# Optimization experiments

Hardware: AMD Instinct MI355X
Metric: run time of the kernel (lower is better)

The kernel has to match this reference:

```python
import jax, jax.numpy as jnp
from jax import lax

D_MODEL = 1024
BATCH = 16
SEQ = 2048
DEPTH = 2
DEC_BATCH = 8
DEC_SEQ = 32
PAST_LEN = 2048

CHUNK = 64
W_ATTN = D_MODEL // 4
W_CONV = D_MODEL // 4
W_GMLP = D_MODEL // 4
W_POOL = D_MODEL // 4
MIX_WIDTH = W_ATTN + W_CONV + W_GMLP + W_POOL
HEAD_DIM = 64
N_Q_HEADS = W_ATTN // HEAD_DIM
N_KV_HEADS = 2
Q_PER_KV = N_Q_HEADS // N_KV_HEADS
KV_WIDTH = N_KV_HEADS * HEAD_DIM
WINDOW = 128
WINDOW_CHUNKS = WINDOW // CHUNK
ROPE_THETA = 500000.0
ROT_DIM = HEAD_DIM // 4
CONV_WIDTH = 3
GMLP_CHUNK = 128
GMLP_GROUPS = 4
GMLP_GROUP_DIM = W_GMLP // GMLP_GROUPS
POOL_WINDOWS = (2, 4, 8, 16)
POOL_GROUP_DIM = W_POOL // len(POOL_WINDOWS)
POOL_HIST = max(POOL_WINDOWS) - 1
D_FF = 2816
FFN_CONV_WIDTH = 3
NORM_EPS = 1e-6
PROJ_WIDTH = W_ATTN + 2 * KV_WIDTH + 3 * W_CONV + 2 * W_GMLP + W_POOL


def split_points():
    sizes = (W_ATTN, KV_WIDTH, KV_WIDTH, W_CONV, W_CONV, W_CONV, W_GMLP, W_GMLP, W_POOL)
    pts, acc = [], 0
    for s in sizes[:-1]:
        acc += s
        pts.append(acc)
    return pts


def rmsnorm(x, g):
    xf = x.astype(jnp.float32)
    y = xf * lax.rsqrt(jnp.mean(xf * xf, axis=-1, keepdims=True) + NORM_EPS)
    return (y * g.astype(jnp.float32)).astype(x.dtype)


def layernorm(x, g, b):
    xf = x.astype(jnp.float32)
    mu = jnp.mean(xf, axis=-1, keepdims=True)
    var = jnp.mean(jnp.square(xf - mu), axis=-1, keepdims=True)
    y = (xf - mu) * lax.rsqrt(var + NORM_EPS) * g.astype(jnp.float32) + b.astype(jnp.float32)
    return y.astype(x.dtype)


def partial_rope(x, pos):
    half = ROT_DIM // 2
    inv_freq = jnp.power(jnp.float32(ROPE_THETA), -jnp.arange(half, dtype=jnp.float32) * (2.0 / ROT_DIM))
    ang = pos.astype(jnp.float32)[:, None] * inv_freq[None, :]
    cos = jnp.cos(ang)[None, :, None, :]
    sin = jnp.sin(ang)[None, :, None, :]
    xf = x.astype(jnp.float32)
    x1 = xf[..., :half]
    x2 = xf[..., half:ROT_DIM]
    out = jnp.concatenate([x1 * cos - x2 * sin, x2 * cos + x1 * sin, xf[..., ROT_DIM:]], axis=-1)
    return out.astype(x.dtype)


def sink_attention(q, k, v, sink, mask):
    s = jnp.einsum('...qkrd,...skd->...krqs', q, k).astype(jnp.float32) * (HEAD_DIM ** -0.5)
    if mask is not None:
        s = jnp.where(mask, s, -jnp.inf)
    sk = sink.astype(jnp.float32)[:, :, None, None]
    m = jnp.maximum(jnp.max(s, axis=-1, keepdims=True), sk)
    p = jnp.exp(s - m)
    w = p / (jnp.sum(p, axis=-1, keepdims=True) + jnp.exp(sk - m))
    return jnp.einsum('...krqs,...skd->...qkrd', w.astype(v.dtype), v)


def window_attention_prompt(q, k, v, sink):
    bsz, t_len = q.shape[:2]
    nc = t_len // CHUNK
    pad = WINDOW_CHUNKS * CHUNK
    kp = jnp.pad(k, ((0, 0), (pad, 0), (0, 0), (0, 0)))
    vp = jnp.pad(v, ((0, 0), (pad, 0), (0, 0), (0, 0)))
    band = [(j * CHUNK, j * CHUNK + t_len) for j in range(WINDOW_CHUNKS + 1)]
    kb = jnp.concatenate([kp[:, a:b].reshape(bsz, nc, CHUNK, N_KV_HEADS, HEAD_DIM) for a, b in band], axis=2)
    vb = jnp.concatenate([vp[:, a:b].reshape(bsz, nc, CHUNK, N_KV_HEADS, HEAD_DIM) for a, b in band], axis=2)
    key_pos = (jnp.arange(nc)[:, None] - WINDOW_CHUNKS) * CHUNK + jnp.arange((WINDOW_CHUNKS + 1) * CHUNK)[None, :]
    mask = (key_pos >= 0)[:, None, None, None, :]
    qb = q.reshape(bsz, nc, CHUNK, N_KV_HEADS, Q_PER_KV, HEAD_DIM)
    o = sink_attention(qb, kb, vb, sink.reshape(N_KV_HEADS, Q_PER_KV), mask)
    return o.reshape(bsz, t_len, W_ATTN)


def window_attention_sample(q, k, v, k_past, v_past, sink):
    bsz, t_len = q.shape[:2]
    kk = jnp.concatenate([k_past, k], axis=1)
    vv = jnp.concatenate([v_past, v], axis=1)
    qb = q.reshape(bsz, t_len, N_KV_HEADS, Q_PER_KV, HEAD_DIM)
    o = sink_attention(qb, kk, vv, sink.reshape(N_KV_HEADS, Q_PER_KV), None)
    return o.reshape(bsz, t_len, W_ATTN)


def causal_dwconv(x, past, w):
    width = w.shape[0]
    t_len = x.shape[1]
    ext = jnp.concatenate([past, x], axis=1)
    y = ext[:, 0:t_len] * w[0]
    for j in range(1, width):
        y = y + ext[:, j:j + t_len] * w[j]
    return y, ext[:, -(width - 1):]


def spatial_gating(u, v, ln_g, ln_b, w_s, b_s, first_chunk):
    u = jax.nn.gelu(u)
    v = layernorm(jax.nn.gelu(v), ln_g, ln_b)
    bsz, t_len, _ = v.shape
    ii = jnp.arange(GMLP_CHUNK)
    mask = (ii[None, :] // CHUNK) <= (ii[:, None] // CHUNK)
    wm = jnp.where(mask[None], w_s, jnp.zeros_like(w_s))
    if first_chunk:
        vb = v.reshape(bsz, t_len, GMLP_GROUPS, GMLP_GROUP_DIM)
        s = jnp.einsum('gij,bjgd->bigd', wm[:, :t_len, :t_len], vb) + b_s[:, :t_len].T[None, :, :, None]
    else:
        nc = t_len // GMLP_CHUNK
        vb = v.reshape(bsz, nc, GMLP_CHUNK, GMLP_GROUPS, GMLP_GROUP_DIM)
        s = jnp.einsum('gij,bcjgd->bcigd', wm, vb) + b_s.T[None, None, :, :, None]
    return u * s.reshape(bsz, t_len, W_GMLP), v


def multiscale_pool(p, past, pos0, w_pool, scale):
    bsz, t_len, _ = p.shape
    ext_in = jnp.concatenate([past, p], axis=1)
    ext = ext_in.astype(jnp.float32)
    cs = jnp.concatenate([jnp.zeros((bsz, 1, W_POOL), jnp.float32), jnp.cumsum(ext, axis=1)], axis=1)
    pos = pos0 + jnp.arange(t_len)
    outs = []
    for g, win in enumerate(POOL_WINDOWS):
        sl = slice(g * POOL_GROUP_DIM, (g + 1) * POOL_GROUP_DIM)
        wsum = cs[:, POOL_HIST + 1:POOL_HIST + 1 + t_len, sl] - cs[:, POOL_HIST + 1 - win:POOL_HIST + 1 - win + t_len, sl]
        cnt = jnp.minimum(pos + 1, win).astype(jnp.float32)[None, :, None]
        outs.append(wsum / cnt - ext[:, POOL_HIST:, sl])
    pooled = jnp.stack(outs, axis=2).astype(p.dtype)
    mixed = jnp.einsum('btgc,gcd->btgd', pooled, w_pool).reshape(bsz, t_len, W_POOL)
    return mixed * scale, ext_in[:, -POOL_HIST:]


def trunk_layer(x, lp, pos0, past):
    bsz, t_len, _ = x.shape
    h = rmsnorm(x, lp['g_mix'])
    z = h @ lp['w_in']
    q, k, v, c_b, c_c, c_h, g_u, g_v, p_in = jnp.split(z, split_points(), axis=-1)
    pos = pos0 + jnp.arange(t_len)
    q = partial_rope(q.reshape(bsz, t_len, N_Q_HEADS, HEAD_DIM), pos)
    k = partial_rope(k.reshape(bsz, t_len, N_KV_HEADS, HEAD_DIM), pos)
    v = v.reshape(bsz, t_len, N_KV_HEADS, HEAD_DIM)
    if past is None:
        o_attn = window_attention_prompt(q, k, v, lp['sink'])
        k_state, v_state = k[:, -WINDOW:], v[:, -WINDOW:]
        conv_past = jnp.zeros((bsz, CONV_WIDTH - 1, W_CONV), x.dtype)
        pool_past = jnp.zeros((bsz, POOL_HIST, W_POOL), x.dtype)
        ffn_past = jnp.zeros((bsz, FFN_CONV_WIDTH - 1, 2 * D_FF), x.dtype)
    else:
        k_past, v_past, conv_past, pool_past, ffn_past = past
        o_attn = window_attention_sample(q, k, v, k_past, v_past, lp['sink'])
        k_state, v_state = k, v
    zc, conv_state = causal_dwconv(c_c * c_h, conv_past, lp['conv_w'])
    o_conv = c_b * zc
    o_gmlp, gmlp_rows = spatial_gating(g_u, g_v, lp['gmlp_ln_g'], lp['gmlp_ln_b'], lp['gmlp_w'], lp['gmlp_b'], past is not None)
    o_pool, pool_state = multiscale_pool(p_in, pool_past, pos0, lp['pool_w'], lp['pool_scale'])
    x = x + jnp.concatenate([o_attn, o_conv, o_gmlp, o_pool], axis=-1) @ lp['w_out']
    up = rmsnorm(x, lp['g_ffn']) @ lp['w_up']
    up, ffn_state = causal_dwconv(up, ffn_past, lp['ffn_conv_w'])
    gate, val = jnp.split(up, 2, axis=-1)
    x = x + (jax.nn.silu(gate) * val) @ lp['w_down']
    return x, (k_state, v_state, conv_state, pool_state, ffn_state, gmlp_rows)


def setup_inputs(seed: int = 0) -> dict:
    key = jax.random.key(seed)
    ks = jax.random.split(key, 24)
    f32 = jnp.float32

    def nrm(k, shape, s):
        return jax.random.normal(k, shape, f32) * s

    return {
        'x_prompt': nrm(ks[0], (BATCH, SEQ, D_MODEL), 1.0),
        'x_sample': nrm(ks[1], (DEC_BATCH, DEC_SEQ, D_MODEL), 1.0),
        'cache_attn_k': nrm(ks[2], (DEC_BATCH, DEPTH, WINDOW, N_KV_HEADS, HEAD_DIM), 1.0),
        'cache_attn_v': nrm(ks[3], (DEC_BATCH, DEPTH, WINDOW, N_KV_HEADS, HEAD_DIM), 1.0),
        'state_conv': nrm(ks[4], (DEC_BATCH, DEPTH, CONV_WIDTH - 1, W_CONV), 1.0),
        'state_pool': nrm(ks[5], (DEC_BATCH, DEPTH, POOL_HIST, W_POOL), 1.0),
        'state_ffn_conv': nrm(ks[6], (DEC_BATCH, DEPTH, FFN_CONV_WIDTH - 1, 2 * D_FF), 1.0),
        'g_mix': 1.0 + nrm(ks[7], (DEPTH, D_MODEL), 0.01),
        'w_in': nrm(ks[8], (DEPTH, D_MODEL, PROJ_WIDTH), D_MODEL ** -0.5),
        'attn_sink': nrm(ks[9], (DEPTH, N_Q_HEADS), 0.5),
        'conv_w': nrm(ks[10], (DEPTH, CONV_WIDTH, W_CONV), CONV_WIDTH ** -0.5),
        'gmlp_ln_g': 1.0 + nrm(ks[11], (DEPTH, W_GMLP), 0.01),
        'gmlp_ln_b': nrm(ks[12], (DEPTH, W_GMLP), 0.01),
        'gmlp_w': nrm(ks[13], (DEPTH, GMLP_GROUPS, GMLP_CHUNK, GMLP_CHUNK), GMLP_CHUNK ** -0.5),
        'gmlp_b': nrm(ks[14], (DEPTH, GMLP_GROUPS, GMLP_CHUNK), 0.01),
        'pool_w': nrm(ks[15], (DEPTH, len(POOL_WINDOWS), POOL_GROUP_DIM, POOL_GROUP_DIM), POOL_GROUP_DIM ** -0.5),
        'pool_scale': 1.0 + nrm(ks[16], (DEPTH, W_POOL), 0.01),
        'w_out': nrm(ks[17], (DEPTH, MIX_WIDTH, D_MODEL), MIX_WIDTH ** -0.5),
        'g_ffn': 1.0 + nrm(ks[18], (DEPTH, D_MODEL), 0.01),
        'w_up': nrm(ks[19], (DEPTH, D_MODEL, 2 * D_FF), D_MODEL ** -0.5),
        'ffn_conv_w': nrm(ks[20], (DEPTH, FFN_CONV_WIDTH, 2 * D_FF), FFN_CONV_WIDTH ** -0.5),
        'w_down': nrm(ks[21], (DEPTH, D_FF, D_MODEL), D_FF ** -0.5),
        'g_final': 1.0 + nrm(ks[22], (D_MODEL,), 0.01),
    }


def reference(x_prompt, x_sample, cache_attn_k, cache_attn_v, state_conv, state_pool, state_ffn_conv,
              g_mix, w_in, attn_sink, conv_w, gmlp_ln_g, gmlp_ln_b, gmlp_w, gmlp_b, pool_w, pool_scale,
              w_out, g_ffn, w_up, ffn_conv_w, w_down, g_final):
    def run(x, pos0, pasts):
        per_layer = []
        for l in range(DEPTH):
            lp = {'g_mix': g_mix[l], 'w_in': w_in[l], 'sink': attn_sink[l], 'conv_w': conv_w[l],
                  'gmlp_ln_g': gmlp_ln_g[l], 'gmlp_ln_b': gmlp_ln_b[l], 'gmlp_w': gmlp_w[l], 'gmlp_b': gmlp_b[l],
                  'pool_w': pool_w[l], 'pool_scale': pool_scale[l], 'w_out': w_out[l], 'g_ffn': g_ffn[l],
                  'w_up': w_up[l], 'ffn_conv_w': ffn_conv_w[l], 'w_down': w_down[l]}
            past = None if pasts is None else tuple(a[:, l] for a in pasts)
            x, st = trunk_layer(x, lp, pos0, past)
            per_layer.append(st)
        states = [jnp.stack([st[i] for st in per_layer], axis=1) for i in range(6)]
        return rmsnorm(x, g_final), states
# ... rest of the reference not shown
```

## Files before the change

### kernel.hip

```cpp
#include <hip/hip_runtime.h>
#include <cstdio>
#include <cstdint>

constexpr int DM = 1024, NB = 16, SEQ = 2048, MP = NB * SEQ, SB = 8, ST = 32, MS = SB * ST, MT = MP + MS;
constexpr int NPROJ = 2048, DFF = 2816, NUP = 2 * DFF, WIN = 128;
constexpr float EPS = 1e-6f;
constexpr int ZQ = 0, ZK = 256, ZV = 384, ZCB = 512, ZCC = 768, ZCH = 1024, ZGU = 1280, ZGV = 1536, ZPI = 1792;
constexpr size_t O_YP = 0, O_YS = 33554432, O_PK = 33816576, O_PV = 34340864, O_PC = 34865152, O_PP = 34881536, O_PF = 35004416,
                 O_SK = 35364864, O_SV = 35430400, O_SC = 35495936, O_SP = 35504128, O_SF = 35565568, O_SG = 35745792, O_END = 35876864;

__device__ __forceinline__ int lane_id() { int l; asm volatile("v_mbcnt_lo_u32_b32 %0, -1, 0\n\tv_mbcnt_hi_u32_b32 %0, -1, %0" : "=v"(l)); return l; }
namespace pg8 {
#define PG8_LAS __attribute__((address_space(3)))
typedef unsigned short bf16_t;
typedef short bf16x8 __attribute__((ext_vector_type(8)));
typedef float f32x4 __attribute__((ext_vector_type(4)));
typedef unsigned u32x4 __attribute__((ext_vector_type(4)));
constexpr int BM = 256, BK = 64, HALF = 128, HTB = HALF * BK * 2, STAGE_BYTES = 8 * HTB, NXCD = 8, WGM = 8;

__host__ __device__ __forceinline__ int lds_byte(int r, int c) { const int st = (r >> 4) * 2 + (c >> 5), rr = r & 15, cc = c & 31, ob = rr * 64 + cc * 2; return st * 1024 + (ob ^ (((ob >> 9) & 1) << 5)); }
__host__ __device__ __forceinline__ void stage_rc(int b, int& R, int& C) { const int st = b / 1024, sb = b % 1024, swz = sb ^ (((sb >> 9) & 1) << 5); R = (st >> 1) * 16 + swz / 64; C = (st & 1) * 32 + (swz % 64) / 2; }
__host__ __device__ __forceinline__ int perm32(int rho) { const int n = rho >> 4, i = rho & 15; return 8 * (i >> 2) + 4 * n + (i & 3); }

struct Unit { int pm, pn; };
struct Gemm { const bf16_t* A; const bf16_t* Bt; int M, N, K, lda; };

struct StaticOrder {
    int nM, nN, nwg, G, c;
    __host__ __device__ void init(int M, int N, int G_, int c_) { nM = M / BM; nN = N / BM; nwg = nM * nN; G = G_; c = c_; }
    __host__ __device__ bool next(int i, Unit& u) const {
        const long L = (long)i * G + c; if (L >= nwg) return false;
        int wgid = (int)L; { const int q = nwg / NXCD, r = nwg % NXCD, xcd = wgid % NXCD, off = wgid / NXCD; wgid = (xcd < r ? xcd * (q + 1) : r * (q + 1) + (xcd - r) * q) + off; }
        const int nig = WGM * nN, gid = wgid / nig, fm = gid * WGM, gsz = (nM - fm) < WGM ? (nM - fm) : WGM;
        u.pm = fm + ((wgid % nig) % gsz); u.pn = (wgid % nig) / gsz; return true;
    }
};

__device__ __forceinline__ unsigned cvt_pk_bf16(float lo, float hi) { unsigned r; asm volatile("v_cvt_pk_bf16_f32 %0, %1, %2" : "=v"(r) : "v"(lo), "v"(hi)); return r; }

template <class Epi, bool ALIGN_EPI, bool SP2>
__device__ __forceinline__ void gemm_phase(PG8_LAS unsigned char* lds, const Gemm g, const StaticOrder& S, const Epi& E, int wid_s) {
    const int lane = lane_id(); const int wid = wid_s, tid = wid * 64 + lane, wr = wid >> 2, wc = wid & 3, fr = lane & 15, fq = lane >> 4;
    const int K = g.K, nt = K / BK, lda = g.lda;
    unsigned voffA[2], voffB[2];
#pragma unroll
    for (int i = 0; i < 2; ++i) { int R, C; stage_rc(tid * 16 + i * 8192, R, C); const int Rb = Epi::PERM ? ((R & ~31) + perm32(R & 31)) : R;
        voffA[i] = (unsigned)((128 * (R >> 6) + (R & 63)) * lda + C) * 2u; voffB[i] = (unsigned)(Rb * K + C) * 2u; }
    const size_t kstep = (size_t)(BK * 2);
    const size_t hstepA = (size_t)64 * lda * 2, hstepB = (size_t)HALF * K * 2;
    const size_t tstepA = (size_t)BM * lda * 2, tstepB = 2 * hstepB;
    const unsigned ldsw = (unsigned)wid * 1024u;
    const int aoff = lds_byte(wr * 64 + fr, fq * 8), boff = lds_byte(wc * 32 + fr, fq * 8);
#define PG8_SA(b, h) (((b) * 2 + (h)) * HTB)
#define PG8_SB(b, h) ((4 + (b) * 2 + (h)) * HTB)
#define PG8_STAGE(bufoff, gbase, voff) do { _Pragma("unroll") for (int _i = 0; _i < 2; ++_i) \
        __builtin_amdgcn_global_load_lds((const unsigned*)((const char*)(gbase) + (voff)[_i]), (PG8_LAS unsigned*)(lds + (bufoff) + ldsw + _i * 8192), 16, 0, 0); } while (0)
#define PG8_LDA(dst, b, h) do { _Pragma("unroll") for (int m = 0; m < 4; ++m) _Pragma("unroll") for (int k = 0; k < 2; ++k) dst[m][k] = *(const PG8_LAS bf16x8*)(lds + PG8_SA(b, h) + aoff + m * 2048 + k * 1024); } while (0)
#define PG8_LDB(dst, b, h) do { _Pragma("unroll") for (int n = 0; n < 2; ++n) _Pragma("unroll") for (int k = 0; k < 2; ++k) dst[n][k] = *(const PG8_LAS bf16x8*)(lds + PG8_SB(b, h) + boff + n * 2048 + k * 1024); } while (0)
#define PG8_MMA(ai, bj, At, Bt) do { __builtin_amdgcn_s_setprio(1); _Pragma("unroll") for (int m = 0; m < 4; ++m) _Pragma("unroll") for (int n = 0; n < 2; ++n) _Pragma("unroll") for (int k = 0; k < 2; ++k) \
        acc[ai][bj][m][n] = __builtin_amdgcn_mfma_f32_16x16x32_bf16(Bt[n][k], At[m][k], acc[ai][bj][m][n], 0, 0, 0); __builtin_amdgcn_s_setprio(0); } while (0)
#define PG8_WAIT_V(n) asm volatile("s_waitcnt vmcnt(" #n ")" ::: "memory")
#define PG8_WAIT_L(n) asm volatile("s_waitcnt lgkmcnt(" #n ")" ::: "memory")
#define PG8_BAR __builtin_amdgcn_s_barrier()
#define PG8_SCHED __builtin_amdgcn_sched_barrier(0)
    Unit cur, nxt; int ui = 0;
    if (!S.next(0, cur)) return;
    f32x4 acc[2][2][4][2];
    typename Epi::InitT ini; E.init_load(ini, cur, wr, wc);
    bf16x8 At[4][2], B0[2][2], B1[2][2];
    const char* cA = (const char*)g.A + (size_t)cur.pm * tstepA; const char* cB = (const char*)g.Bt + (size_t)cur.pn * tstepB;
    E.prep(cur, 0, wid, lane);
    if constexpr (SP2) {
        PG8_STAGE(PG8_SB(0, 0), cB, voffB); PG8_STAGE(PG8_SB(0, 1), cB + hstepB, voffB); PG8_STAGE(PG8_SA(0, 0), cA, voffA); PG8_STAGE(PG8_SA(0, 1), cA + hstepA, voffA);
        if (wr == 1) PG8_BAR;
        PG8_WAIT_V(2); PG8_BAR;
        PG8_STAGE(PG8_SB(1, 0), cB + kstep, voffB); PG8_STAGE(PG8_SA(1, 0), cA + kstep, voffA); PG8_STAGE(PG8_SB(1, 1), cB + hstepB + kstep, voffB);
        PG8_WAIT_V(6); PG8_BAR;
    } else {
        PG8_STAGE(PG8_SB(0, 0), cB, voffB); PG8_STAGE(PG8_SA(0, 0), cA, voffA); PG8_STAGE(PG8_SB(0, 1), cB + hstepB, voffB); PG8_STAGE(PG8_SA(0, 1), cA + hstepA, voffA);
        if (wr == 1) PG8_BAR;
        PG8_WAIT_V(4); PG8_BAR;
        PG8_STAGE(PG8_SB(1, 0), cB + kstep, voffB); PG8_STAGE(PG8_SA(1, 0), cA + kstep, voffA); PG8_STAGE(PG8_SB(1, 1), cB + hstepB + kstep, voffB);
        PG8_WAIT_V(6); PG8_BAR;
    }
    E.init_finish(acc, ini);
    for (;;) {
        const bool has_next = S.next(ui + 1, nxt);
        const char* nA = has_next ? (const char*)g.A + (size_t)nxt.pm * tstepA : cA; const char* nB = has_next ? (const char*)g.Bt + (size_t)nxt.pn * tstepB : cB;
        for (int t = 0; t < nt; t += 2) {
            const bool last = (t == nt - 2);
            const char* a1 = cA + (size_t)(t + 1) * kstep;
            const char* a2 = last ? nA : cA + (size_t)(t + 2) * kstep; const char* b2 = last ? nB : cB + (size_t)(t + 2) * kstep;
            const char* a3 = a2 + kstep; const char* b3 = b2 + kstep;
            if (last && has_next) E.prep(nxt, ui + 1, wid, lane);
            if constexpr (SP2) {
            PG8_LDB(B0, 0, 0); PG8_LDB(B1, 0, 1); PG8_SCHED; PG8_LDA(At, 0, 0); PG8_STAGE(PG8_SA(1, 1), a1 + hstepA, voffA);
            PG8_WAIT_V(8); PG8_WAIT_L(0); PG8_BAR; PG8_MMA(0, 0, At, B0); PG8_MMA(0, 1, At, B1); PG8_BAR; PG8_SCHED;
            PG8_LDA(At, 0, 1); PG8_STAGE(PG8_SB(0, 0), b2, voffB); PG8_STAGE(PG8_SB(0, 1), b2 + hstepB, voffB); PG8_STAGE(PG8_SA(0, 0), a2, voffA);
            PG8_WAIT_V(8); PG8_WAIT_L(0); PG8_BAR; PG8_MMA(1, 0, At, B0); PG8_MMA(1, 1, At, B1); PG8_BAR; PG8_SCHED;
            PG8_LDB(B0, 1, 0); PG8_LDB(B1, 1, 1); PG8_SCHED; PG8_LDA(At, 1, 0); PG8_STAGE(PG8_SA(0, 1), a2 + hstepA, voffA);
            PG8_WAIT_V(8); PG8_WAIT_L(0); PG8_BAR; PG8_MMA(0, 0, At, B0); PG8_MMA(0, 1, At, B1); PG8_BAR; PG8_SCHED;
            PG8_LDA(At, 1, 1); PG8_STAGE(PG8_SB(1, 0), b3, voffB); PG8_STAGE(PG8_SB(1, 1), b3 + hstepB, voffB); PG8_STAGE(PG8_SA(1, 0), a3, voffA);
// ... 68 lines not shown
#pragma unroll
        for (int ai = 0; ai < 2; ++ai)
#pragma unroll
            for (int m = 0; m < 4; ++m)
#pragma unroll
                for (int bj = 0; bj < 2; ++bj) { const u32x4 r = it.r[ai][m][bj];
                    acc[ai][bj][m][0] = (f32x4){__builtin_bit_cast(float, r.x << 16), __builtin_bit_cast(float, r.x & 0xffff0000u), __builtin_bit_cast(float, r.y << 16), __builtin_bit_cast(float, r.y & 0xffff0000u)};
                    acc[ai][bj][m][1] = (f32x4){__builtin_bit_cast(float, r.z << 16), __builtin_bit_cast(float, r.z & 0xffff0000u), __builtin_bit_cast(float, r.w << 16), __builtin_bit_cast(float, r.w & 0xffff0000u)}; }
    }
};
template <int MODE> struct EpiRow : ZeroInit {
    static constexpr bool PERM = true;
    bf16_t* O; int ldc; const float* ssq; int nparts; PG8_LAS float* aux; const float* rope; PG8_LAS unsigned char* stg;
    __device__ __forceinline__ void prep(const Unit& u, int ui, int wid, int) const {
        const int lane = lane_id();
        if (wid < 4) {
#pragma unroll
            for (int p = 0; p < 4; ++p)
            __builtin_amdgcn_global_load_lds((const unsigned*)(ssq + (size_t)p * MT + u.pm * BM + wid * 64 + lane), (PG8_LAS unsigned*)(aux + ((ui & 1) * 4 + p) * 256 + wid * 64), 4, 0, 0); }
    }
    __device__ __forceinline__ void operator()(const f32x4 (&acc)[2][2][4][2], const Unit& u, int ui, int wr, int wc, int, int) const {
        const int lane_ = lane_id(), fr = lane_ & 15, fq = lane_ >> 4;
        const PG8_LAS float* ax = aux + (ui & 1) * 1024;
        PG8_LAS unsigned char* sw = stg + (wr * 4 + wc) * 1280 + fr * 80 + fq * 16; const PG8_LAS unsigned char* sr = stg + (wr * 4 + wc) * 1280 + (lane_ >> 2) * 80 + (lane_ & 3) * 16;
#pragma unroll
        for (int ai = 0; ai < 2; ++ai)
#pragma unroll
            for (int m = 0; m < 4; ++m) {
                const int rl = wr * HALF + ai * 64 + m * 16 + fr; const int row = u.pm * BM + rl; const float ssum = (ax[rl] + ax[256 + rl]) + (ax[512 + rl] + ax[768 + rl]); const float rs = __builtin_amdgcn_rsqf(ssum * (1.0f / DM) + EPS);
                bf16_t* rowp = O + (size_t)(u.pm * BM + wr * HALF + ai * 64 + m * 16 + (lane_ >> 2)) * ldc + u.pn * BM + wc * 32 + 8 * (lane_ & 3);
                f32x4 cs[4];
                const bool dorope = (MODE == 1) && (u.pn <= 1) && ((wc & 1) == 0);
                if (MODE == 1) { if (dorope && fq < 2) { const int pos = row < MP ? (row & (SEQ - 1)) : (SEQ + ((row - MP) & (ST - 1))); const f32x4* rp = (const f32x4*)(rope + (size_t)pos * 16);
                    cs[0] = rp[0]; cs[1] = rp[1]; cs[2] = rp[2]; cs[3] = rp[3]; } else { cs[0] = cs[1] = cs[2] = cs[3] = (f32x4){1.f, 0.f, 1.f, 0.f}; } }
#pragma unroll
                for (int bj = 0; bj < 2; ++bj) {
                    f32x4 v0 = acc[ai][bj][m][0] * rs, v1 = acc[ai][bj][m][1] * rs;
                    if (MODE == 1) { if (dorope && (u.pn == 0 || bj == 0)) {
                        f32x4 o0, o1;
#pragma unroll
                        for (int e = 0; e < 4; ++e) { o0[e] = __shfl_xor(v0[e], 16); o1[e] = __shfl_xor(v1[e], 16); }
                        if (fq < 2) { const float sg = fq == 0 ? -1.f : 1.f;
                            v0 = (f32x4){v0[0] * cs[0][0] + sg * o0[0] * cs[0][1], v0[1] * cs[0][2] + sg * o0[1] * cs[0][3], v0[2] * cs[1][0] + sg * o0[2] * cs[1][1], v0[3] * cs[1][2] + sg * o0[3] * cs[1][3]};
                            v1 = (f32x4){v1[0] * cs[2][0] + sg * o1[0] * cs[2][1], v1[1] * cs[2][2] + sg * o1[1] * cs[2][3], v1[2] * cs[3][0] + sg * o1[2] * cs[3][1], v1[3] * cs[3][2] + sg * o1[3] * cs[3][3]}; }
                    } }
                    u32x4 w; w.x = cvt_pk_bf16(v0[0], v0[1]); w.y = cvt_pk_bf16(v0[2], v0[3]); w.z = cvt_pk_bf16(v1[0], v1[1]); w.w = cvt_pk_bf16(v1[2], v1[3]);
                    *(PG8_LAS u32x4*)sw = w; const u32x4 w2 = *(const PG8_LAS u32x4*)sr; *(u32x4*)(rowp + bj * HALF) = w2;
                }
            }
    }
};
__device__ __forceinline__ float dpp_ror1(float v) { return __builtin_bit_cast(float, __builtin_amdgcn_mov_dpp(__builtin_bit_cast(int, v), 0x121, 0xf, 0xf, true)); }
__device__ __forceinline__ float dpp_ror2(float v) { return __builtin_bit_cast(float, __builtin_amdgcn_mov_dpp(__builtin_bit_cast(int, v), 0x122, 0xf, 0xf, true)); }
struct EpiUpAct : ZeroInit {
    static constexpr bool PERM = true;
    bf16_t* act; const float* ssq; int nparts; PG8_LAS float* aux; PG8_LAS f32x4* xch; PG8_LAS float* wl; const float* fcw; float* head; float* tail; float* fout;
    __device__ __forceinline__ void prep(const Unit& u, int ui, int wid, int) const {
        const int lane = lane_id();
        if (wid < 4) {
#pragma unroll
            for (int p = 0; p < 4; ++p)
            __builtin_amdgcn_global_load_lds((const unsigned*)(ssq + (size_t)p * MT + u.pm * BM + wid * 64 + lane), (PG8_LAS unsigned*)(aux + ((ui & 1) * 4 + p) * 256 + wid * 64), 4, 0, 0); }
        else {
#pragma unroll
            for (int k = 0; k < 3; ++k) { const int c = (wid - 4) * 3 + k, j = c >> 2, bj = (c >> 1) & 1, hf = c & 1;
                __builtin_amdgcn_global_load_lds((const unsigned*)(fcw + (size_t)j * NUP + bj * DFF + u.pn * HALF + hf * 64 + lane), (PG8_LAS unsigned*)(wl + (ui & 1) * 768 + c * 64), 4, 0, 0); } }
    }
    __device__ __forceinline__ void operator()(const f32x4 (&acc)[2][2][4][2], const Unit& u, int ui, int wr, int wc, int, int) const {
        const int lane_ = lane_id(), fr = lane_ & 15, fq = lane_ >> 4;
        const PG8_LAS float* ax = aux + (ui & 1) * 1024; const PG8_LAS float* wq = wl + (ui & 1) * 768;
        float rs[2][4];
#pragma unroll
        for (int ai = 0; ai < 2; ++ai)
#pragma unroll
            for (int m = 0; m < 4; ++m) { const int rl = wr * HALF + ai * 64 + m * 16 + fr; const float ssum = (ax[rl] + ax[256 + rl]) + (ax[512 + rl] + ax[768 + rl]); rs[ai][m] = __builtin_amdgcn_rsqf(ssum * (1.0f / DM) + EPS); }
        const int cl = wc * 32 + 8 * fq;
        if (fr >= 14) {
#pragma unroll
            for (int bj = 0; bj < 2; ++bj)
#pragma unroll
                for (int n = 0; n < 2; ++n) { const f32x4 x = acc[1][bj][3][n] * rs[1][3];
                    if (wr == 0) xch[((bj * 4 + wc) * 2 + n) * 8 + fq * 2 + (fr - 14)] = x;
                    else { *(f32x4*)(tail + (size_t)(u.pm * 2 + (fr - 14)) * NUP + u.pn * BM + bj * HALF + cl + 4 * n) = x;
                        if ((u.pm & 7) == 7) *(f32x4*)(fout + (size_t)((u.pm >> 3) * 4 + (fr - 14)) * NUP + bj * DFF + u.pn * HALF + cl + 4 * n) = x; } }
        }
        if (fr < 2 && wr == 0) {
#pragma unroll
            for (int bj = 0; bj < 2; ++bj)
#pragma unroll
                for (int n = 0; n < 2; ++n) *(f32x4*)(head + (size_t)(u.pm * 2 + fr) * NUP + u.pn * BM + bj * HALF + cl + 4 * n) = acc[0][bj][0][n] * rs[0][0];
        }
        asm volatile("s_waitcnt lgkmcnt(0)" ::: "memory"); __builtin_amdgcn_s_barrier(); asm volatile("" ::: "memory");
        const bool f1 = fr >= 1, f2 = fr >= 2;
        bf16_t* arow = act + (size_t)(u.pm * BM + wr * HALF + fr) * DFF + u.pn * HALF + cl;
        unsigned pk0[8][2];
#pragma unroll
        for (int n = 0; n < 2; ++n) {
            f32x4 wg[3], wv[3];
#pragma unroll
            for (int j = 0; j < 3; ++j) { wg[j] = *(const PG8_LAS f32x4*)(wq + (j * 2 + 0) * 128 + cl + 4 * n); wv[j] = *(const PG8_LAS f32x4*)(wq + (j * 2 + 1) * 128 + cl + 4 * n); }
            f32x4 hg = (f32x4){0.f, 0.f, 0.f, 0.f}, hv = hg;
            if (wr == 1 && fr >= 14) { hg = xch[((0 * 4 + wc) * 2 + n) * 8 + fq * 2 + (fr - 14)]; hv = xch[((1 * 4 + wc) * 2 + n) * 8 + fq * 2 + (fr - 14)]; }
            f32x4 r1g, r2g, r1v, r2v;
#pragma unroll
            for (int e = 0; e < 4; ++e) { r1g[e] = dpp_ror1(hg[e]); r2g[e] = dpp_ror2(hg[e]); r1v[e] = dpp_ror1(hv[e]); r2v[e] = dpp_ror2(hv[e]); }
#pragma unroll
            for (int blk = 0; blk < 8; ++blk) {
                const int ai = blk >> 2, m = blk & 3;
                const f32x4 xg = acc[ai][0][m][n] * rs[ai][m], xv = acc[ai][1][m][n] * rs[ai][m];
                f32x4 a;
#pragma unroll
                for (int e = 0; e < 4; ++e) {
                    const float c1g = dpp_ror1(xg[e]), c2g = dpp_ror2(xg[e]), c1v = dpp_ror1(xv[e]), c2v = dpp_ror2(xv[e]);
                    const float yg = wg[2][e] * xg[e] + wg[1][e] * (f1 ? c1g : r1g[e]) + wg[0][e] * (f2 ? c2g : r2g[e]);
                    const float yv = wv[2][e] * xv[e] + wv[1][e] * (f1 ? c1v : r1v[e]) + wv[0][e] * (f2 ? c2v : r2v[e]);
                    a[e] = yg * __builtin_amdgcn_rcpf(1.f + __builtin_amdgcn_exp2f(-1.4426950408889634f * yg)) * yv;
                    r1g[e] = c1g; r2g[e] = c2g; r1v[e] = c1v; r2v[e] = c2v;
                }
                if (n == 0) { pk0[blk][0] = cvt_pk_bf16(a[0], a[1]); pk0[blk][1] = cvt_pk_bf16(a[2], a[3]); }
                else { u32x4 w; w.x = pk0[blk][0]; w.y = pk0[blk][1]; w.z = cvt_pk_bf16(a[0], a[1]); w.w = cvt_pk_bf16(a[2], a[3]);
                    { bf16_t* sp_ = arow + (size_t)blk * 16 * DFF; asm volatile("global_store_dwordx4 %0, %1, off nt sc1\n\ts_nop 1" :: "v"(sp_), "v"(w) : "memory"); } }
            }
        }
    }
};
struct EpiRes : ResidInit {
    static constexpr bool PERM = true;
    const bf16_t* xin; bf16_t* xout; float* ssq_out; PG8_LAS float* red;
    __device__ __forceinline__ void prep(const Unit&, int, int, int) const {}
    __device__ __forceinline__ void init_load(InitT& it, const Unit& u, int wr, int wc) const { resid_load(it, xin, u, wr, wc); }
    __device__ __forceinline__ void operator()(const f32x4 (&acc)[2][2][4][2], const Unit& u, int ui, int wr, int wc, int, int) const {
        const int lane_ = lane_id(), fr = lane_ & 15, fq = lane_ >> 4;
        const int col0 = u.pn * BM + wc * 32 + 8 * fq;
#pragma unroll
        for (int ai = 0; ai < 2; ++ai) {
            const int rl0 = wr * HALF + ai * 64 + fr; const size_t off0 = (size_t)(u.pm * BM + rl0) * DM + col0;
#pragma unroll
            for (int m = 0; m < 4; ++m) {
                float sq = 0.f;
#pragma unroll
                for (int bj = 0; bj < 2; ++bj) {
                    const f32x4 v0 = acc[ai][bj][m][0], v1 = acc[ai][bj][m][1];
                    u32x4 w; w.x = cvt_pk_bf16(v0[0], v0[1]); w.y = cvt_pk_bf16(v0[2], v0[3]); w.z = cvt_pk_bf16(v1[0], v1[1]); w.w = cvt_pk_bf16(v1[2], v1[3]);
                    *(u32x4*)(xout + off0 + (size_t)m * 16 * DM + bj * HALF) = w;
                    const float q0 = __builtin_bit_cast(float, w.x << 16), q1 = __builtin_bit_cast(float, w.x & 0xffff0000u), q2 = __builtin_bit_cast(float, w.y << 16), q3 = __builtin_bit_cast(float, w.y & 0xffff0000u);
                    const float q4 = __builtin_bit_cast(float, w.z << 16), q5 = __builtin_bit_cast(float, w.z & 0xffff0000u), q6 = __builtin_bit_cast(float, w.w << 16), q7 = __builtin_bit_cast(float, w.w & 0xffff0000u);
                    sq += (q0 * q0 + q1 * q1) + (q2 * q2 + q3 * q3) + (q4 * q4 + q5 * q5) + (q6 * q6 + q7 * q7);
                }
                sq += __shfl_xor(sq, 16); sq += __shfl_xor(sq, 32);
                if (fq == 0) red[wc * 256 + rl0 + m * 16] = sq;
            }
        }
        asm volatile("s_waitcnt lgkmcnt(0)" ::: "memory"); __builtin_amdgcn_s_barrier(); asm volatile("" ::: "memory");
        if (wr == 0) { const int t = wc * 64 + lane_; ssq_out[(size_t)u.pn * MT + u.pm * BM + t] = (red[t] + red[256 + t]) + (red[512 + t] + red[768 + t]); }
    }
};
struct EpiFinal : ResidInit {
    static constexpr bool PERM = true;
    const bf16_t* xin; float* yout; const float* gfin; float* xbuf; unsigned* cnt; PG8_LAS float* red;
    __device__ __forceinline__ void prep(const Unit&, int, int, int) const {}
    __device__ __forceinline__ void init_load(InitT& it, const Unit& u, int wr, int wc) const { resid_load(it, xin, u, wr, wc); }
    __device__ __forceinline__ void operator()(const f32x4 (&acc)[2][2][4][2], const Unit& u, int ui, int wr, int wc, int, int) const {
        const int lane_ = lane_id(), fr = lane_ & 15, fq = lane_ >> 4;
        const int col0 = u.pn * BM + wc * 32 + 8 * fq;
        f32x4 gv[2][2];
#pragma unroll
        for (int bj = 0; bj < 2; ++bj) { gv[bj][0] = *(const f32x4*)(gfin + col0 + bj * HALF); gv[bj][1] = *(const f32x4*)(gfin + col0 + bj * HALF + 4); }
#define EF_X(ai, m, bj, v0, v1) const f32x4 v0 = acc[ai][bj][m][0], v1 = acc[ai][bj][m][1];
#pragma unroll
        for (int ai = 0; ai < 2; ++ai)
#pragma unroll
            for (int m = 0; m < 4; ++m) { float sq = 0.f;
#pragma unroll
                for (int bj = 0; bj < 2; ++bj) { EF_X(ai, m, bj, v0, v1)
                    sq += (v0[0] * v0[0] + v0[1] * v0[1]) + (v0[2] * v0[2] + v0[3] * v0[3]) + (v1[0] * v1[0] + v1[1] * v1[1]) + (v1[2] * v1[2] + v1[3] * v1[3]); }
                sq += __shfl_xor(sq, 16); sq += __shfl_xor(sq, 32);
// ... 528 lines not shown
#pragma unroll
            for (int r = 0; r < 4; ++r) { const int m = m0 + r * NGW; if (m < MT) { const float* xr = m < MP ? AIN(I_XP) + (size_t)m * DM : AIN(I_XS) + (size_t)(m - MP) * DM; const GAS f32x4* x4 = (const GAS f32x4*)xr + lane;
#pragma unroll
                for (int j = 0; j < 4; ++j) v[r][j] = x4[64 * j]; } }
#pragma unroll
            for (int r = 0; r < 4; ++r) { const int m = m0 + r * NGW; if (m < MT) { float s = 0.f;
                GAS unsigned long long* o8 = (GAS unsigned long long*)(xb + (size_t)m * DM) + lane;
#pragma unroll
                for (int j = 0; j < 4; ++j) { const unsigned w0 = pk2(v[r][j].x, v[r][j].y), w1 = pk2(v[r][j].z, v[r][j].w); o8[64 * j] = (unsigned long long)w0 | ((unsigned long long)w1 << 32);
                    s += (bflo(w0) * bflo(w0) + bfhi(w0) * bfhi(w0)) + (bflo(w1) * bflo(w1) + bfhi(w1) * bfhi(w1)); }
                s = wave_sum(s);
                if (m < MP) { if (lane < 4) ssqA[(size_t)lane * MT + m] = lane == 0 ? s : 0.f; } else if (lane == 0) ssqSA[m - MP] = s; } }
        }
        for (int i = bx * 512 + tid; i < (SEQ + ST) * 8; i += G * 512) {
            const int pos = i >> 3, f = i & 7;
            const double invf[8] = {1.0, 0.19392274474868576, 0.03760603093086393, 0.007292664737217109, 0.001414213562373095, 0.0002742481756762073, 5.318295896944988e-05, 1.031338537721246e-05};
            double fr = 1.0;
#pragma unroll
            for (int j = 0; j < 8; ++j) fr = (f == j) ? invf[j] : fr;
            const float ang = (float)pos * (float)fr; double s, c; sincos_d((double)ang, s, c);
            rope[2 * i] = (float)c; rope[2 * i + 1] = (float)s;
        }
        for (int i = bx * 512 + tid; i < 2 * 4 * 128 * 128; i += G * 512) { const int j = i & 127, ii = (i >> 7) & 127; gwb[i] = (bf16)((j >> 6) <= (ii >> 6) ? f2bf(AIN(I_GW)[i]) : 0u); }
        for (int i = bx * 512 + tid; i < 2 * 4 * 64 * 64; i += G * 512) { const int c = i & 63, d = (i >> 6) & 63, lg = i >> 12; wpT[i] = (bf16)f2bf(AIN(I_PW)[(size_t)(lg * 64 + c) * 64 + d]); }
        SEAM(0);
    }

    for (int l = 0; l < 2; ++l) {
        const int pb = 1 + 6 * l;
        if (IN(pb)) { DERIVE()
            pg8::Gemm g{xb, Win_t + (size_t)l * NPROJ * DM, MP, NPROJ, DM, DM}; pg8::StaticOrder S; S.init(MP, NPROJ, G, bx);
            pg8::EpiRow<1> E{{}, zb, NPROJ, ssqA, l == 0 ? 1 : 4, aux, rope, L + AUX_OFF + 16384};
            pg8::gemm_phase<pg8::EpiRow<1>, true, true>(L, g, S, E, wave);
            {
                LAS float* rsl = (LAS float*)(L + SG_AUX); const int np = l == 0 ? 1 : 32;
                for (int su = bx; su < 256; su += G) { const int t0 = (su & 3) * 64, n0 = (su >> 2) * 32;
                    if (tid < 64) { float sq = 0.f; for (int p = 0; p < np; ++p) sq += ssqSA[p * 256 + t0 + tid]; rsl[tid] = __builtin_amdgcn_rsqf(sq * (1.0f / DM) + EPS); }
                    f32x16 acc2[2]; sg_accumulate<2, 2>(xb + (size_t)MP * DM, DM, Win_t + (size_t)l * NPROJ * DM, DM, t0, n0, 2 * wave, L + wave * SG_STG, lane, acc2);
                    const int rt = wave >> 2, rg = wave & 3;
                    const f32x4 v = sg_reduce<2, 8>(acc2, wave, L, lane, rt, rg, 0, true);
                    const int tl = 32 * rt + (lane & 31); const float rs = rsl[tl];
                    v2u w; w.x = cvtpk(v[0] * rs, v[1] * rs); w.y = cvtpk(v[2] * rs, v[3] * rs);
                    *(v2u*)(zb + (size_t)(MP + t0 + tl) * NPROJ + n0 + 8 * rg + 4 * (lane >> 5)) = w;
                    __syncthreads(); }
            }
            SEAM(pb);
        }
        if (IN(pb + 1)) { DERIVE()
            MixCtx C{zb, mixb, out, l, rope, gwb, wpT};
            for (int u = bx; u < 256 + 4 * SB; u += G) {
                if (u < 256) { const Seg sg = seg_prompt(u);
                    attn_unit(C, sg, AIN(I_SINK), AIN(I_CK), AIN(I_CV), L, wave);
                    gmlp_unit(C, sg, AIN(I_LNG), AIN(I_LNB), AIN(I_GB), L, wave);
                    conv_unit(C, sg, AIN(I_CONVW), AIN(I_SCONV), wave);
                    pool_unit(C, sg, AIN(I_SPOOL), AIN(I_PSC), L, wave);
                } else { const Seg sg = seg_sample((u - 256) >> 2); const int kind = (u - 256) & 3;
                    if (kind == 0) conv_unit(C, sg, AIN(I_CONVW), AIN(I_SCONV), wave);
                    else if (kind == 1) attn_unit(C, sg, AIN(I_SINK), AIN(I_CK), AIN(I_CV), L, wave);
                    else if (kind == 2) gmlp_unit(C, sg, AIN(I_LNG), AIN(I_LNB), AIN(I_GB), L, wave);
                    else pool_unit(C, sg, AIN(I_SPOOL), AIN(I_PSC), L, wave);
                }
            }
            SEAM(pb + 1);
        }
        if (IN(pb + 2)) { DERIVE()
            pg8::Gemm g{mixb, Wout_t + (size_t)l * DM * DM, MP, DM, DM, DM}; pg8::StaticOrder S; S.init(MP, DM, G, bx);
            pg8::EpiRes E{{}, xb, xb, ssqB, aux};
            pg8::gemm_phase<pg8::EpiRes, true, true>(L, g, S, E, wave);
            {
                LAS float* red = (LAS float*)(L + SG_AUX);
                for (int su = bx; su < 256; su += G) { const int t0 = (su & 7) * 32, cb = su >> 3, n0 = cb * 32;
                    f32x16 acc1[1]; sg_accumulate<1, 2>(mixb + (size_t)MP * DM, DM, Wout_t + (size_t)l * DM * DM, DM, t0, n0, 2 * wave, L + wave * SG_STG, lane, acc1);
                    const bool valid = wave < 4; const f32x4 v = sg_reduce<1, 8>(acc1, wave, L, lane, 0, wave & 3, 0, valid);
                    sres_epilogue<1>(valid, v, t0, n0, cb, 0, wave & 3, lane, tid, xb + (size_t)MP * DM, ssqSB, red); }
            }
            SEAM(pb + 2);
        }
        if (IN(pb + 3)) { DERIVE()
            pg8::Gemm g{xb, Wup_t + (size_t)l * NUP * DM, MP, NUP, DM, DM}; pg8::StaticOrder S; S.init(MP, NUP, G, bx);
            pg8::EpiUpAct E{{}, actb, ssqB, 4, aux, (LAS f32x4*)(L + AUX_OFF + 8192), (LAS float*)(L + AUX_OFF + 10240), AIN(I_FCW) + (size_t)l * 3 * NUP, headf, tailf, out + O_PF + (size_t)l * 2 * NUP};
            pg8::gemm_phase<pg8::EpiUpAct, true, true>(L, g, S, E, wave);
            {
                LAS float* rsl = (LAS float*)(L + SG_AUX);
                for (int su = bx; su < 4 * (NUP / 32); su += G) { const int t0 = (su & 3) * 64, n0 = (su >> 2) * 32;
                    if (tid < 64) { float sq = 0.f; for (int p = 0; p < 32; ++p) sq += ssqSB[p * 256 + t0 + tid]; rsl[tid] = __builtin_amdgcn_rsqf(sq * (1.0f / DM) + EPS); }
                    f32x16 acc2[2]; sg_accumulate<2, 2>(xb + (size_t)MP * DM, DM, Wup_t + (size_t)l * NUP * DM, DM, t0, n0, 2 * wave, L + wave * SG_STG, lane, acc2);
                    const int rt = wave >> 2, rg = wave & 3;
                    const f32x4 v = sg_reduce<2, 8>(acc2, wave, L, lane, rt, rg, 0, true);
                    const int tl = 32 * rt + (lane & 31); const float rs = rsl[tl];
                    v2u w; w.x = cvtpk(v[0] * rs, v[1] * rs); w.y = cvtpk(v[2] * rs, v[3] * rs);
                    *(v2u*)(upsb + (size_t)(t0 + tl) * NUP + n0 + 8 * rg + 4 * (lane >> 5)) = w;
                    __syncthreads(); }
            }
            SEAM(pb + 3);
        }
        if (IN(5)) { DERIVE()
            constexpr int NCG = DFF / 8, NFIX = 112 * NCG, NSMP = MS * NCG;
            const float* fcw = AIN(I_FCW) + (size_t)l * 3 * NUP;
            for (int task = bx * 512 + tid; task < NFIX + NSMP; task += G * 512) {
                const bool smp = task >= NFIX; const int tk = smp ? task - NFIX : task; const int q = tk / NCG, ch = (tk % NCG) * 8;
                const int ic = 256 * (ch >> 7) + (ch & 127);
                float wg[3][8], wv[3][8];
#pragma unroll
                for (int j = 0; j < 3; ++j) { const f32x4 a0 = *(const f32x4*)(fcw + j * NUP + ch), a1 = *(const f32x4*)(fcw + j * NUP + ch + 4), c0 = *(const f32x4*)(fcw + j * NUP + DFF + ch), c1 = *(const f32x4*)(fcw + j * NUP + DFF + ch + 4);
#pragma unroll
                    for (int e = 0; e < 4; ++e) { wg[j][e] = a0[e]; wg[j][4 + e] = a1[e]; wv[j][e] = c0[e]; wv[j][4 + e] = c1[e]; } }
                if (!smp) {
                    float gh[2][8], vh[2][8];
                    const int pm = (q / 7) * 8 + (q % 7) + 1;
#pragma unroll
                    for (int j = 0; j < 2; ++j) { const float* tp = tailf + (size_t)((pm - 1) * 2 + j) * NUP + ic; const f32x4 a0 = *(const f32x4*)tp, a1 = *(const f32x4*)(tp + 4), c0 = *(const f32x4*)(tp + 128), c1 = *(const f32x4*)(tp + 132);
#pragma unroll
                        for (int e = 0; e < 4; ++e) { gh[j][e] = a0[e]; gh[j][4 + e] = a1[e]; vh[j][e] = c0[e]; vh[j][4 + e] = c1[e]; } }
#pragma unroll
                    for (int r = 0; r < 2; ++r) { const float* hp = headf + (size_t)(pm * 2 + r) * NUP + ic; const f32x4 a0 = *(const f32x4*)hp, a1 = *(const f32x4*)(hp + 4), c0 = *(const f32x4*)(hp + 128), c1 = *(const f32x4*)(hp + 132);
                        float gg[8] = {a0[0], a0[1], a0[2], a0[3], a1[0], a1[1], a1[2], a1[3]}, vv[8] = {c0[0], c0[1], c0[2], c0[3], c1[0], c1[1], c1[2], c1[3]}; float o[8];
#pragma unroll
                        for (int e = 0; e < 8; ++e) { const float Gc = wg[0][e] * gh[0][e] + wg[1][e] * gh[1][e] + wg[2][e] * gg[e]; const float Vc = wv[0][e] * vh[0][e] + wv[1][e] * vh[1][e] + wv[2][e] * vv[e];
                            o[e] = silu_f(Gc) * Vc; gh[0][e] = gh[1][e]; gh[1][e] = gg[e]; vh[0][e] = vh[1][e]; vh[1][e] = vv[e]; }
                        v4u w; w.x = pk2(o[0], o[1]); w.y = pk2(o[2], o[3]); w.z = pk2(o[4], o[5]); w.w = pk2(o[6], o[7]);
                        *(v4u*)(actb + (size_t)(pm * 256 + r) * DFF + ch) = w; }
                } else {
                    const int b = q >> 5, r = q & 31;
                    float xg[3][8], xv[3][8];
#pragma unroll
                    for (int j = 0; j < 3; ++j) { const int rr = r - 2 + j;
                        if (rr >= 0) { const bf16* rp = upsb + (size_t)(b * ST + rr) * NUP + ic; const v4u a = *(const v4u*)rp, c = *(const v4u*)(rp + 128);
                            xg[j][0] = bflo(a.x); xg[j][1] = bfhi(a.x); xg[j][2] = bflo(a.y); xg[j][3] = bfhi(a.y); xg[j][4] = bflo(a.z); xg[j][5] = bfhi(a.z); xg[j][6] = bflo(a.w); xg[j][7] = bfhi(a.w);
                            xv[j][0] = bflo(c.x); xv[j][1] = bfhi(c.x); xv[j][2] = bflo(c.y); xv[j][3] = bfhi(c.y); xv[j][4] = bflo(c.z); xv[j][5] = bfhi(c.z); xv[j][6] = bflo(c.w); xv[j][7] = bfhi(c.w); }
                        else { const float* st = AIN(I_SFFN) + (size_t)((b * 2 + l) * 2 + (rr + 2)) * NUP; const f32x4 a0 = *(const f32x4*)(st + ch), a1 = *(const f32x4*)(st + ch + 4), c0 = *(const f32x4*)(st + DFF + ch), c1 = *(const f32x4*)(st + DFF + ch + 4);
#pragma unroll
                            for (int e = 0; e < 4; ++e) { xg[j][e] = a0[e]; xg[j][4 + e] = a1[e]; xv[j][e] = c0[e]; xv[j][4 + e] = c1[e]; } } }
                    float o[8];
#pragma unroll
// ... 58 lines not shown
```

Baseline: 1.833 ms.

## Remap up-projection GEMM A rows so each lane owns consecutive tokens for the FFN conv

The up-projection GEMM now loads A rows in a permuted order, so each MFMA lane row holds 8 consecutive tokens. The fused causal depthwise conv in the epilogue can then use in-register neighbours instead of two DPP rotates per element. Only one row_shr:1 DPP is needed per block boundary, and the head/tail exchange with the neighbouring wave is simplified to match. The rms scales are read as vectors, and the output store stride changes to match the new row mapping. The order of the conv and pool mixer units is also swapped. The remap changes the global load access pattern for A and depends on the index arithmetic being exactly right.

```diff
diff --git a/kernel.hip b/kernel.hip
--- a/kernel.hip
+++ b/kernel.hip
@@ -38,16 +38,16 @@
 
 __device__ __forceinline__ unsigned cvt_pk_bf16(float lo, float hi) { unsigned r; asm volatile("v_cvt_pk_bf16_f32 %0, %1, %2" : "=v"(r) : "v"(lo), "v"(hi)); return r; }
 
-template <class Epi, bool ALIGN_EPI, bool SP2>
+template <class Epi, bool ALIGN_EPI, bool SP2, bool AROW8 = false>
 __device__ __forceinline__ void gemm_phase(PG8_LAS unsigned char* lds, const Gemm g, const StaticOrder& S, const Epi& E, int wid_s) {
     const int lane = lane_id(); const int wid = wid_s, tid = wid * 64 + lane, wr = wid >> 2, wc = wid & 3, fr = lane & 15, fq = lane >> 4;
     const int K = g.K, nt = K / BK, lda = g.lda;
     unsigned voffA[2], voffB[2];
 #pragma unroll
     for (int i = 0; i < 2; ++i) { int R, C; stage_rc(tid * 16 + i * 8192, R, C); const int Rb = Epi::PERM ? ((R & ~31) + perm32(R & 31)) : R;
-        voffA[i] = (unsigned)((128 * (R >> 6) + (R & 63)) * lda + C) * 2u; voffB[i] = (unsigned)(Rb * K + C) * 2u; }
+        voffA[i] = (unsigned)((AROW8 ? (128 * (R >> 6) + 8 * (R & 15) + ((R >> 4) & 3)) : (128 * (R >> 6) + (R & 63))) * lda + C) * 2u; voffB[i] = (unsigned)(Rb * K + C) * 2u; }
     const size_t kstep = (size_t)(BK * 2);
-    const size_t hstepA = (size_t)64 * lda * 2, hstepB = (size_t)HALF * K * 2;
+    const size_t hstepA = (size_t)(AROW8 ? 4 : 64) * lda * 2, hstepB = (size_t)HALF * K * 2;
     const size_t tstepA = (size_t)BM * lda * 2, tstepB = 2 * hstepB;
     const unsigned ldsw = (unsigned)wid * 1024u;
     const int aoff = lds_byte(wr * 64 + fr, fq * 8), boff = lds_byte(wc * 32 + fr, fq * 8);
@@ -222,6 +222,7 @@
 };
 __device__ __forceinline__ float dpp_ror1(float v) { return __builtin_bit_cast(float, __builtin_amdgcn_mov_dpp(__builtin_bit_cast(int, v), 0x121, 0xf, 0xf, true)); }
 __device__ __forceinline__ float dpp_ror2(float v) { return __builtin_bit_cast(float, __builtin_amdgcn_mov_dpp(__builtin_bit_cast(int, v), 0x122, 0xf, 0xf, true)); }
+__device__ __forceinline__ float ua_shr1(float old, float v) { asm volatile("s_nop 1\n\tv_mov_b32_dpp %0, %1 row_shr:1 row_mask:0xf bank_mask:0xf" : "+v"(old) : "v"(v)); return old; }
 struct EpiUpAct : ZeroInit {
     static constexpr bool PERM = true;
     bf16_t* act; const float* ssq; int nparts; PG8_LAS float* aux; PG8_LAS f32x4* xch; PG8_LAS float* wl; const float* fcw; float* head; float* tail; float* fout;
@@ -237,61 +238,79 @@
                 __builtin_amdgcn_global_load_lds((const unsigned*)(fcw + (size_t)j * NUP + bj * DFF + u.pn * HALF + hf * 64 + lane), (PG8_LAS unsigned*)(wl + (ui & 1) * 768 + c * 64), 4, 0, 0); } }
     }
     __device__ __forceinline__ void operator()(const f32x4 (&acc)[2][2][4][2], const Unit& u, int ui, int wr, int wc, int, int) const {
+        typedef float f32x2 __attribute__((ext_vector_type(2)));
         const int lane_ = lane_id(), fr = lane_ & 15, fq = lane_ >> 4;
         const PG8_LAS float* ax = aux + (ui & 1) * 1024; const PG8_LAS float* wq = wl + (ui & 1) * 768;
-        float rs[2][4];
-#pragma unroll
-        for (int ai = 0; ai < 2; ++ai)
-#pragma unroll
-            for (int m = 0; m < 4; ++m) { const int rl = wr * HALF + ai * 64 + m * 16 + fr; const float ssum = (ax[rl] + ax[256 + rl]) + (ax[512 + rl] + ax[768 + rl]); rs[ai][m] = __builtin_amdgcn_rsqf(ssum * (1.0f / DM) + EPS); }
+        float rs[8];
+        { const int rl = wr * HALF + 8 * fr;
+#pragma unroll
+          for (int h = 0; h < 2; ++h) { const f32x4 p0 = *(const PG8_LAS f32x4*)(ax + rl + 4 * h), p1 = *(const PG8_LAS f32x4*)(ax + 256 + rl + 4 * h), p2 = *(const PG8_LAS f32x4*)(ax + 512 + rl + 4 * h), p3 = *(const PG8_LAS f32x4*)(ax + 768 + rl + 4 * h);
+#pragma unroll
+              for (int k = 0; k < 4; ++k) rs[4 * h + k] = __builtin_amdgcn_rsqf(((p0[k] + p1[k]) + (p2[k] + p3[k])) * (1.0f / DM) + EPS); } }
         const int cl = wc * 32 + 8 * fq;
-        if (fr >= 14) {
+        if (fr == 15) {
 #pragma unroll
             for (int bj = 0; bj < 2; ++bj)
 #pragma unroll
-                for (int n = 0; n < 2; ++n) { const f32x4 x = acc[1][bj][3][n] * rs[1][3];
-                    if (wr == 0) xch[((bj * 4 + wc) * 2 + n) * 8 + fq * 2 + (fr - 14)] = x;
-                    else { *(f32x4*)(tail + (size_t)(u.pm * 2 + (fr - 14)) * NUP + u.pn * BM + bj * HALF + cl + 4 * n) = x;
-                        if ((u.pm & 7) == 7) *(f32x4*)(fout + (size_t)((u.pm >> 3) * 4 + (fr - 14)) * NUP + bj * DFF + u.pn * HALF + cl + 4 * n) = x; } }
-        }
-        if (fr < 2 && wr == 0) {
+                for (int n = 0; n < 2; ++n)
+#pragma unroll
+                    for (int k = 0; k < 2; ++k) { const f32x4 x = acc[1][bj][2 + k][n] * rs[6 + k];
+                        if (wr == 0) xch[((bj * 4 + wc) * 2 + n) * 8 + fq * 2 + k] = x;
+                        else { *(f32x4*)(tail + (size_t)(u.pm * 2 + k) * NUP + u.pn * BM + bj * HALF + cl + 4 * n) = x;
+                            if ((u.pm & 7) == 7) *(f32x4*)(fout + (size_t)((u.pm >> 3) * 4 + k) * NUP + bj * DFF + u.pn * HALF + cl + 4 * n) = x; } }
+        }
+        if (fr == 0 && wr == 0) {
 #pragma unroll
             for (int bj = 0; bj < 2; ++bj)
 #pragma unroll
-                for (int n = 0; n < 2; ++n) *(f32x4*)(head + (size_t)(u.pm * 2 + fr) * NUP + u.pn * BM + bj * HALF + cl + 4 * n) = acc[0][bj][0][n] * rs[0][0];
+                for (int n = 0; n < 2; ++n)
+#pragma unroll
+                    for (int k = 0; k < 2; ++k) *(f32x4*)(head + (size_t)(u.pm * 2 + k) * NUP + u.pn * BM + bj * HALF + cl + 4 * n) = acc[0][bj][k][n] * rs[k];
         }
         asm volatile("s_waitcnt lgkmcnt(0)" ::: "memory"); __builtin_amdgcn_s_barrier(); asm volatile("" ::: "memory");
-        const bool f1 = fr >= 1, f2 = fr >= 2;
-        bf16_t* arow = act + (size_t)(u.pm * BM + wr * HALF + fr) * DFF + u.pn * HALF + cl;
+        bf16_t* arow = act + (size_t)(u.pm * BM + wr * HALF + 8 * fr) * DFF + u.pn * HALF + cl;
         unsigned pk0[8][2];
+#define UA_SHR1(old_, v_) ua_shr1((old_), (v_))
 #pragma unroll
         for (int n = 0; n < 2; ++n) {
             f32x4 wg[3], wv[3];
 #pragma unroll
             for (int j = 0; j < 3; ++j) { wg[j] = *(const PG8_LAS f32x4*)(wq + (j * 2 + 0) * 128 + cl + 4 * n); wv[j] = *(const PG8_LAS f32x4*)(wq + (j * 2 + 1) * 128 + cl + 4 * n); }
-            f32x4 hg = (f32x4){0.f, 0.f, 0.f, 0.f}, hv = hg;
-            if (wr == 1 && fr >= 14) { hg = xch[((0 * 4 + wc) * 2 + n) * 8 + fq * 2 + (fr - 14)]; hv = xch[((1 * 4 + wc) * 2 + n) * 8 + fq * 2 + (fr - 14)]; }
-            f32x4 r1g, r2g, r1v, r2v;
-#pragma unroll
-            for (int e = 0; e < 4; ++e) { r1g[e] = dpp_ror1(hg[e]); r2g[e] = dpp_ror2(hg[e]); r1v[e] = dpp_ror1(hv[e]); r2v[e] = dpp_ror2(hv[e]); }
+            f32x4 hg6 = (f32x4){0.f, 0.f, 0.f, 0.f}, hg7 = hg6, hv6 = hg6, hv7 = hg6;
+            if (wr == 1 && fr == 0) { hg6 = xch[((0 * 4 + wc) * 2 + n) * 8 + fq * 2 + 0]; hg7 = xch[((0 * 4 + wc) * 2 + n) * 8 + fq * 2 + 1];
+                                      hv6 = xch[((1 * 4 + wc) * 2 + n) * 8 + fq * 2 + 0]; hv7 = xch[((1 * 4 + wc) * 2 + n) * 8 + fq * 2 + 1]; }
+            unsigned pkn[8][2];
+#pragma unroll
+            for (int ep = 0; ep < 2; ++ep) {
+                const int e0 = 2 * ep, e1 = 2 * ep + 1;
+                f32x2 xg[8], xv[8];
+#pragma unroll
+                for (int blk = 0; blk < 8; ++blk) { const f32x4 ag = acc[blk >> 2][0][blk & 3][n], av = acc[blk >> 2][1][blk & 3][n];
+                    xg[blk] = (f32x2){ag[e0], ag[e1]} * rs[blk]; xv[blk] = (f32x2){av[e0], av[e1]} * rs[blk]; }
+                const f32x2 sg7 = (f32x2){UA_SHR1(hg7[e0], xg[7][0]), UA_SHR1(hg7[e1], xg[7][1])}, sg6 = (f32x2){UA_SHR1(hg6[e0], xg[6][0]), UA_SHR1(hg6[e1], xg[6][1])};
+                const f32x2 sv7 = (f32x2){UA_SHR1(hv7[e0], xv[7][0]), UA_SHR1(hv7[e1], xv[7][1])}, sv6 = (f32x2){UA_SHR1(hv6[e0], xv[6][0]), UA_SHR1(hv6[e1], xv[6][1])};
+                const f32x2 g2 = (f32x2){wg[2][e0], wg[2][e1]}, g1 = (f32x2){wg[1][e0], wg[1][e1]}, g0 = (f32x2){wg[0][e0], wg[0][e1]};
+                const f32x2 v2 = (f32x2){wv[2][e0], wv[2][e1]}, v1 = (f32x2){wv[1][e0], wv[1][e1]}, v0 = (f32x2){wv[0][e0], wv[0][e1]};
+#pragma unroll
+                for (int blk = 0; blk < 8; ++blk) {
+                    const f32x2 pg1 = blk >= 1 ? xg[blk >= 1 ? blk - 1 : 0] : sg7, pg2 = blk >= 2 ? xg[blk >= 2 ? blk - 2 : 0] : (blk == 1 ? sg7 : sg6);
+                    const f32x2 pv1 = blk >= 1 ? xv[blk >= 1 ? blk - 1 : 0] : sv7, pv2 = blk >= 2 ? xv[blk >= 2 ? blk - 2 : 0] : (blk == 1 ? sv7 : sv6);
+                    const f32x2 yg = g2 * xg[blk] + g1 * pg1 + g0 * pg2;
+                    const f32x2 yv = v2 * xv[blk] + v1 * pv1 + v0 * pv2;
+                    const f32x2 t = yg * -1.4426950408889634f;
+                    const f32x2 d = (f32x2){__builtin_amdgcn_exp2f(t[0]), __builtin_amdgcn_exp2f(t[1])} + 1.f;
+                    const f32x2 a = yg * yv * (f32x2){__builtin_amdgcn_rcpf(d[0]), __builtin_amdgcn_rcpf(d[1])};
+                    pkn[blk][ep] = cvt_pk_bf16(a[0], a[1]);
+                }
+            }
 #pragma unroll
             for (int blk = 0; blk < 8; ++blk) {
-                const int ai = blk >> 2, m = blk & 3;
-                const f32x4 xg = acc[ai][0][m][n] * rs[ai][m], xv = acc[ai][1][m][n] * rs[ai][m];
-                f32x4 a;
-#pragma unroll
-                for (int e = 0; e < 4; ++e) {
-                    const float c1g = dpp_ror1(xg[e]), c2g = dpp_ror2(xg[e]), c1v = dpp_ror1(xv[e]), c2v = dpp_ror2(xv[e]);
-                    const float yg = wg[2][e] * xg[e] + wg[1][e] * (f1 ? c1g : r1g[e]) + wg[0][e] * (f2 ? c2g : r2g[e]);
-                    const float yv = wv[2][e] * xv[e] + wv[1][e] * (f1 ? c1v : r1v[e]) + wv[0][e] * (f2 ? c2v : r2v[e]);
-                    a[e] = yg * __builtin_amdgcn_rcpf(1.f + __builtin_amdgcn_exp2f(-1.4426950408889634f * yg)) * yv;
-                    r1g[e] = c1g; r2g[e] = c2g; r1v[e] = c1v; r2v[e] = c2v;
-                }
-                if (n == 0) { pk0[blk][0] = cvt_pk_bf16(a[0], a[1]); pk0[blk][1] = cvt_pk_bf16(a[2], a[3]); }
-                else { u32x4 w; w.x = pk0[blk][0]; w.y = pk0[blk][1]; w.z = cvt_pk_bf16(a[0], a[1]); w.w = cvt_pk_bf16(a[2], a[3]);
-                    { bf16_t* sp_ = arow + (size_t)blk * 16 * DFF; asm volatile("global_store_dwordx4 %0, %1, off nt sc1\n\ts_nop 1" :: "v"(sp_), "v"(w) : "memory"); } }
-            }
-        }
+                if (n == 0) { pk0[blk][0] = pkn[blk][0]; pk0[blk][1] = pkn[blk][1]; }
+                else { u32x4 w; w.x = pk0[blk][0]; w.y = pk0[blk][1]; w.z = pkn[blk][0]; w.w = pkn[blk][1];
+                    { bf16_t* sp_ = arow + (size_t)blk * DFF; asm volatile("global_store_dwordx4 %0, %1, off nt sc1\n\ts_nop 1" :: "v"(sp_), "v"(w) : "memory"); } }
+            }
+        }
+#undef UA_SHR1
     }
 };
 struct EpiRes : ResidInit {
@@ -926,8 +945,8 @@
                 if (u < 256) { const Seg sg = seg_prompt(u);
                     attn_unit(C, sg, AIN(I_SINK), AIN(I_CK), AIN(I_CV), L, wave);
                     gmlp_unit(C, sg, AIN(I_LNG), AIN(I_LNB), AIN(I_GB), L, wave);
+                    pool_unit(C, sg, AIN(I_SPOOL), AIN(I_PSC), L, wave);
                     conv_unit(C, sg, AIN(I_CONVW), AIN(I_SCONV), wave);
-                    pool_unit(C, sg, AIN(I_SPOOL), AIN(I_PSC), L, wave);
                 } else { const Seg sg = seg_sample((u - 256) >> 2); const int kind = (u - 256) & 3;
                     if (kind == 0) conv_unit(C, sg, AIN(I_CONVW), AIN(I_SCONV), wave);
                     else if (kind == 1) attn_unit(C, sg, AIN(I_SINK), AIN(I_CK), AIN(I_CV), L, wave);
@@ -953,7 +972,7 @@
         if (IN(pb + 3)) { DERIVE()
             pg8::Gemm g{xb, Wup_t + (size_t)l * NUP * DM, MP, NUP, DM, DM}; pg8::StaticOrder S; S.init(MP, NUP, G, bx);
             pg8::EpiUpAct E{{}, actb, ssqB, 4, aux, (LAS f32x4*)(L + AUX_OFF + 8192), (LAS float*)(L + AUX_OFF + 10240), AIN(I_FCW) + (size_t)l * 3 * NUP, headf, tailf, out + O_PF + (size_t)l * 2 * NUP};
-            pg8::gemm_phase<pg8::EpiUpAct, true, true>(L, g, S, E, wave);
+            pg8::gemm_phase<pg8::EpiUpAct, true, true, true>(L, g, S, E, wave);
             {
                 LAS float* rsl = (LAS float*)(L + SG_AUX);
                 for (int su = bx; su < 4 * (NUP / 32); su += G) { const int t0 = (su & 3) * 64, n0 = (su >> 2) * 32;
```

Result: faster. 1.791 ms (-2.3%).
